# Performance work log

Measured on AMD Instinct MI355X. Metric: run time of the kernel, lower is better.

## Reference

```python
"""Hybrid bidirectional encoder trunk with Hymba-style parallel head groups.

Each of the DEPTH layers applies:
  one combined input projection of the (post-normalised) residual stream whose columns are
  partitioned into a bidirectional chunkwise mLSTM head group and a multi-head latent
  attention (MLA) head group -> per-group transforms -> concat -> one output projection
  -> DeepNorm post-LayerNorm -> gated MLP with a centred depthwise conv (ConvFFN)
  -> DeepNorm post-LayerNorm.
16 learned meta tokens are prepended to every sequence and dropped from the outputs.

Inputs : x_prompt (BATCH, SEQ, D_MODEL), x_sample (DEC_BATCH, DEC_SEQ, D_MODEL), weights.
Outputs: (y_prompt (BATCH, SEQ, D_MODEL), y_sample (DEC_BATCH, DEC_SEQ, D_MODEL)).
"""
import jax, jax.numpy as jnp
from jax import lax

D_MODEL = 2048
BATCH = 4
SEQ = 4096
DEPTH = 4
DEC_BATCH = 8
DEC_SEQ = 4096

N_META = 16
ML_HEADS = 4
ML_HEAD_DIM = 256
ML_WIDTH = ML_HEADS * ML_HEAD_DIM
ML_CHUNK = 64
META_PAD = ML_CHUNK - N_META
N_GATES = 4 * ML_HEADS
I_GATE_BIAS = 0.0
F_GATE_BIAS = 3.0
MLA_HEADS = 8
Q_LORA = 512
KV_LORA = 256
QK_NOPE = 128
QK_ROPE = 64
V_HEAD = 128
MLA_WIDTH = MLA_HEADS * V_HEAD
ROPE_THETA = 10000.0
ATTN_BLOCK = 128
MIX_WIDTH = ML_WIDTH + MLA_WIDTH
IN_COLS = 4 * ML_WIDTH + N_GATES + Q_LORA + KV_LORA + QK_ROPE
IN_SPLITS = (ML_WIDTH, 2 * ML_WIDTH, 3 * ML_WIDTH, 4 * ML_WIDTH,
             4 * ML_WIDTH + N_GATES,
             4 * ML_WIDTH + N_GATES + Q_LORA,
             4 * ML_WIDTH + N_GATES + Q_LORA + KV_LORA)
D_FF = 5632
CONV_W = 3
ALPHA = (2 * DEPTH) ** 0.25
BETA = (8 * DEPTH) ** -0.25
EPS = 1e-5
NEG = -1e30


def _layer_norm(x, g, b):
    xf = x.astype(jnp.float32)
    mu = jnp.mean(xf, axis=-1, keepdims=True)
    var = jnp.mean(jnp.square(xf - mu), axis=-1, keepdims=True)
    y = (xf - mu) * lax.rsqrt(var + EPS) * g.astype(jnp.float32) + b.astype(jnp.float32)
    return y.astype(x.dtype)


def _rms_norm(x, g):
    xf = x.astype(jnp.float32)
    y = xf * lax.rsqrt(jnp.mean(jnp.square(xf), axis=-1, keepdims=True) + EPS) * g.astype(jnp.float32)
    return y.astype(x.dtype)


def _rope_tables(seqlen):
    inv_freq = ROPE_THETA ** (-jnp.arange(0, QK_ROPE, 2, dtype=jnp.float32) / QK_ROPE)
    ang = jnp.arange(seqlen, dtype=jnp.float32)[:, None] * inv_freq[None, :]
    return jnp.cos(ang), jnp.sin(ang)


def _rope(x, cos, sin):
    half = QK_ROPE // 2
    xf = x.astype(jnp.float32)
    x1, x2 = xf[..., :half], xf[..., half:]
    return jnp.concatenate([x1 * cos - x2 * sin, x1 * sin + x2 * cos], axis=-1).astype(x.dtype)


def _mlstm_scan(q, k, v, log_i, log_f):
    bsz, nh, plen, dh = q.shape
    n_chunks = plen // ML_CHUNK

    def to_chunks(a):
        a = a.reshape(a.shape[:2] + (n_chunks, ML_CHUNK) + a.shape[3:])
        return jnp.moveaxis(a, 2, 0)

    lower = jnp.tril(jnp.ones((ML_CHUNK, ML_CHUNK), dtype=bool))

    def step(carry, inp):
        c_state, n_state, m_state = carry
        qc, kc, vc, lic, lfc = inp
        b = jnp.cumsum(lfc, axis=-1)
        d_mat = b[..., :, None] - b[..., None, :] + lic[..., None, :]
        d_mat = jnp.where(lower, d_mat, -jnp.inf)
        m_inter = b + m_state[..., None]
        m_t = jnp.maximum(m_inter, jnp.max(d_mat, axis=-1))
        w_inter = jnp.exp(m_inter - m_t)
        s = jnp.einsum('bhtd,bhsd->bhts', qc, kc) * jnp.exp(d_mat - m_t[..., None])
        num = (w_inter[..., None] * jnp.einsum('bhtd,bhde->bhte', qc, c_state)
               + jnp.einsum('bhts,bhse->bhte', s, vc))
        den = w_inter * jnp.einsum('bhtd,bhd->bht', qc, n_state) + jnp.sum(s, axis=-1)
        h = num / jnp.maximum(jnp.abs(den), jnp.exp(-m_t))[..., None]
        b_last = b[..., -1]
        g = b_last[..., None] - b + lic
        m_new = jnp.maximum(b_last + m_state, jnp.max(g, axis=-1))
        a = jnp.exp(b_last + m_state - m_new)
        w = jnp.exp(g - m_new[..., None])
        c_new = a[..., None, None] * c_state + jnp.einsum('bhs,bhsd,bhse->bhde', w, kc, vc)
        n_new = a[..., None] * n_state + jnp.einsum('bhs,bhsd->bhd', w, kc)
        return (c_new, n_new, m_new), h

    init = (jnp.zeros((bsz, nh, dh, dh), jnp.float32),
            jnp.zeros((bsz, nh, dh), jnp.float32),
            jnp.zeros((bsz, nh), jnp.float32))
    _, h = lax.scan(step, init, (to_chunks(q), to_chunks(k), to_chunks(v),
                                 to_chunks(log_i), to_chunks(log_f)))
    return jnp.moveaxis(h, 0, 2).reshape(bsz, nh, plen, dh)


def _mlstm_group(u_q, u_k, u_v, u_o, u_gate, b_gate, norm_g):
    bsz, seqlen, _ = u_q.shape
    f32 = jnp.float32

    def heads(a):
        return a.astype(f32).reshape(bsz, seqlen, ML_HEADS, ML_HEAD_DIM).transpose(0, 2, 1, 3)

    def pad(a, value=0.0):
        widths = ((0, 0), (0, 0), (META_PAD, 0)) + ((0, 0),) * (a.ndim - 3)
        return jnp.pad(a, widths, constant_values=value)

    def flip(a):
        return jnp.flip(a, axis=2)

    q = pad(heads(u_q))
    k = pad(heads(u_k) * ML_HEAD_DIM ** -0.5)
    v = pad(heads(u_v))
    gates = (u_gate.astype(f32) + b_gate.astype(f32)).transpose(0, 2, 1)
    i_fw, f_fw, i_bw, f_bw = jnp.split(gates, 4, axis=1)
    h_fw = _mlstm_scan(q, k, v, pad(i_fw, NEG), pad(jax.nn.log_sigmoid(f_fw)))
    h_bw = flip(_mlstm_scan(flip(q), flip(k), flip(v),
                            flip(pad(i_bw, NEG)), flip(pad(jax.nn.log_sigmoid(f_bw)))))
    h = (h_fw + h_bw)[:, :, META_PAD:]
    mu = jnp.mean(h, axis=-1, keepdims=True)
    var = jnp.mean(jnp.square(h - mu), axis=-1, keepdims=True)
    h = (h - mu) * lax.rsqrt(var + EPS) * norm_g.astype(f32).reshape(ML_HEADS, 1, ML_HEAD_DIM)
    h = h.transpose(0, 2, 1, 3).reshape(bsz, seqlen, ML_WIDTH)
    return (jax.nn.sigmoid(u_o.astype(f32)) * h).astype(u_o.dtype)


def _mla_group(u_dq, u_dkv, u_kr, q_norm_g, kv_norm_g, w_uq, w_ukv, cos, sin):
    bsz, seqlen, _ = u_dq.shape
    q = (_rms_norm(u_dq, q_norm_g) @ w_uq).reshape(bsz, seqlen, MLA_HEADS, QK_NOPE + QK_ROPE)
    q_nope = q[..., :QK_NOPE]
    q_rope = _rope(q[..., QK_NOPE:], cos[:, None, :], sin[:, None, :])
    kv = (_rms_norm(u_dkv, kv_norm_g) @ w_ukv).reshape(bsz, seqlen, MLA_HEADS, QK_NOPE + V_HEAD)
    k_nope, v = kv[..., :QK_NOPE], kv[..., QK_NOPE:]
    k_rope = _rope(u_kr, cos, sin)
    scale = (QK_NOPE + QK_ROPE) ** -0.5

    def attend(blk):
        qn, qr = blk
        s = (jnp.einsum('bthd,bshd->bhts', qn, k_nope)
             + jnp.einsum('bthd,bsd->bhts', qr, k_rope))
        p = jax.nn.softmax(s.astype(jnp.float32) * scale, axis=-1).astype(v.dtype)
        return jnp.einsum('bhts,bshd->bthd', p, v)

    o_meta = attend((q_nope[:, :N_META], q_rope[:, :N_META]))
    n_real = seqlen - N_META
    n_blocks = n_real // ATTN_BLOCK

    def to_blocks(a):
        a = a[:, N_META:].reshape((bsz, n_blocks, ATTN_BLOCK) + a.shape[2:])
        return jnp.moveaxis(a, 1, 0)

    o_real = lax.map(attend, (to_blocks(q_nope), to_blocks(q_rope)))
    o_real = jnp.moveaxis(o_real, 0, 1).reshape(bsz, n_real, MLA_HEADS, V_HEAD)
    return jnp.concatenate([o_meta, o_real], axis=1).reshape(bsz, seqlen, MLA_WIDTH)


def _dwconv(g, w, b):
    seqlen = g.shape[1]
    half = CONV_W // 2
    gp = jnp.pad(g, ((0, 0), (half, half), (0, 0)))
    out = gp[:, 0:seqlen] * w[0]
    for j in range(1, CONV_W):
        out = out + gp[:, j:j + seqlen] * w[j]
    return out + b


def _layer(h, cos, sin, w_in, b_gate, ml_norm_g, q_norm_g, kv_norm_g, w_uq, w_ukv, w_out,
           ln1_g, ln1_b, w_up, conv_w, conv_b, w_down, ln2_g, ln2_b):
    u = h @ w_in
    u_q, u_k, u_v, u_o, u_gate, u_dq, u_dkv, u_kr = jnp.split(u, IN_SPLITS, axis=-1)
    mix = jnp.concatenate([
        _mlstm_group(u_q, u_k, u_v, u_o, u_gate, b_gate, ml_norm_g),
        _mla_group(u_dq, u_dkv, u_kr, q_norm_g, kv_norm_g, w_uq, w_ukv, cos, sin),
    ], axis=-1) @ w_out
    h = _layer_norm(ALPHA * h + mix, ln1_g, ln1_b)
    gate, val = jnp.split(h @ w_up, 2, axis=-1)
    ffn = (jax.nn.silu(_dwconv(gate, conv_w, conv_b)) * val) @ w_down
    return _layer_norm(ALPHA * h + ffn, ln2_g, ln2_b)


def _trunk(x, meta_tokens, params):
    bsz = x.shape[0]
    meta = jnp.broadcast_to(meta_tokens.astype(x.dtype)[None], (bsz, N_META, D_MODEL))
    h = jnp.concatenate([meta, x], axis=1)
    cos, sin = _rope_tables(h.shape[1])
    for l in range(DEPTH):
        h = _layer(h, cos, sin, *[p[l] for p in params])
    return h[:, N_META:]


def setup_inputs(seed: int = 0) -> dict:
    key = jax.random.key(seed)
    ks = jax.random.split(key, 24)

    def nrm(k, shape, scale):
        return jax.random.normal(k, shape, jnp.float32) * scale

    gate_offset = jnp.repeat(jnp.array([I_GATE_BIAS, F_GATE_BIAS, I_GATE_BIAS, F_GATE_BIAS],
                                       jnp.float32), ML_HEADS)
    return {
        'x_prompt': nrm(ks[0], (BATCH, SEQ, D_MODEL), 1.0),
        'x_sample': nrm(ks[1], (DEC_BATCH, DEC_SEQ, D_MODEL), 1.0),
        'meta_tokens': nrm(ks[2], (N_META, D_MODEL), 1.0),
        'w_in': nrm(ks[3], (DEPTH, D_MODEL, IN_COLS), D_MODEL ** -0.5),
        'b_gates': gate_offset + nrm(ks[4], (DEPTH, N_GATES), 0.1),
        'ml_norm_g': 1.0 + nrm(ks[5], (DEPTH, ML_WIDTH), 0.02),
        'q_norm_g': 1.0 + nrm(ks[6], (DEPTH, Q_LORA), 0.02),
        'kv_norm_g': 1.0 + nrm(ks[7], (DEPTH, KV_LORA), 0.02),
        'w_uq': nrm(ks[8], (DEPTH, Q_LORA, MLA_HEADS * (QK_NOPE + QK_ROPE)), Q_LORA ** -0.5),
        'w_ukv': nrm(ks[9], (DEPTH, KV_LORA, MLA_HEADS * (QK_NOPE + V_HEAD)), KV_LORA ** -0.5),
        'w_out': nrm(ks[10], (DEPTH, MIX_WIDTH, D_MODEL), MIX_WIDTH ** -0.5 * BETA),
        'ln1_g': 1.0 + nrm(ks[11], (DEPTH, D_MODEL), 0.02),
        'ln1_b': nrm(ks[12], (DEPTH, D_MODEL), 0.02),
        'w_up': nrm(ks[13], (DEPTH, D_MODEL, 2 * D_FF), D_MODEL ** -0.5),
        'conv_w': nrm(ks[14], (DEPTH, CONV_W, D_FF), CONV_W ** -0.5),
        'conv_b': nrm(ks[15], (DEPTH, D_FF), 0.02),
        'w_down': nrm(ks[16], (DEPTH, D_FF, D_MODEL), D_FF ** -0.5 * BETA),
        'ln2_g': 1.0 + nrm(ks[17], (DEPTH, D_MODEL), 0.02),
        'ln2_b': nrm(ks[18], (DEPTH, D_MODEL), 0.02),
    }


def reference(x_prompt, x_sample, meta_tokens, w_in, b_gates, ml_norm_g, q_norm_g, kv_norm_g,
              w_uq, w_ukv, w_out, ln1_g, ln1_b, w_up, conv_w, conv_b, w_down, ln2_g, ln2_b):
    params = (w_in, b_gates, ml_norm_g, q_norm_g, kv_norm_g, w_uq, w_ukv, w_out,
              ln1_g, ln1_b, w_up, conv_w, conv_b, w_down, ln2_g, ln2_b)
    y_prompt = _trunk(x_prompt, meta_tokens, params)
    y_sample = _trunk(x_sample, meta_tokens, params)
    return (y_prompt, y_sample)
```

## Files before the change

kernel.hip:

```cpp
#include <hip/hip_runtime.h>
#include <cstdio>
#include <cstdint>

#define LAS __attribute__((address_space(3)))
#define GAS __attribute__((address_space(1)))
typedef float f32x2 __attribute__((ext_vector_type(2)));
typedef float f32x8 __attribute__((ext_vector_type(8)));
typedef float f32x16 __attribute__((ext_vector_type(16)));
typedef unsigned u32x2 __attribute__((ext_vector_type(2)));
typedef short s16x4 __attribute__((ext_vector_type(4)));
typedef __bf16 bf16x2v __attribute__((ext_vector_type(2)));

constexpr int DM = 2048, NSEQ = 12, LREAL = 4096, NMETA = 16, DEPTH = 4;
constexpr int NMAIN = NSEQ * LREAL;
constexpr int MROW0 = NMAIN;
constexpr int NTOK = NMAIN + NSEQ * NMETA;
constexpr int NPAN = 193, TP = NPAN * 256;
constexpr int PMETA = 192;
constexpr int INC = 4944, NIN = 5120;
constexpr int DFF = 5632, NUP = 2 * DFF;
constexpr int MLW = 1024, NQ = 1536, NKV = 2048;
constexpr float ALPHA = 1.681792830507429f;
constexpr float EPS = 1e-5f;
constexpr float NEGBIG = -1e30f;

constexpr size_t MiB = 1u << 20;
constexpr size_t WS_CTL = 0, CTL_BYTES = 1 * MiB;
constexpr size_t WS_COS = 1 * MiB;
constexpr size_t WS_SIN = WS_COS + (size_t)4112 * 32 * 4;
constexpr size_t WS_PAR = 2 * MiB + 128 * 1024;
constexpr int PO_BG = 0, PO_MLG = PO_BG + DEPTH * 16, PO_QG = PO_MLG + DEPTH * 1024, PO_KVG = PO_QG + DEPTH * 512, PO_L1G = PO_KVG + DEPTH * 256, PO_L1B = PO_L1G + DEPTH * 2048,
              PO_CW = PO_L1B + DEPTH * 2048, PO_CB = PO_CW + DEPTH * 3 * 5632, PO_L2G = PO_CB + DEPTH * 5632, PO_L2B = PO_L2G + DEPTH * 2048, PO_ONE = PO_L2B + DEPTH * 2048, PO_ZERO = PO_ONE + 2048, PO_END = PO_ZERO + 2048;
static_assert(WS_PAR + (size_t)PO_END * 4 <= 3 * MiB && WS_PAR >= 1 * MiB + 2 * 4112 * 32 * 4, "PAR block placement");
constexpr size_t WS_WIN = 3 * MiB;
constexpr size_t WS_WUQ = WS_WIN + (size_t)NIN * DM * 2;
constexpr size_t WS_WUKV = WS_WUQ + (size_t)NQ * 512 * 2;
constexpr size_t WS_WOUT = WS_WUKV + (size_t)NKV * 256 * 2;
constexpr size_t WS_WUP = WS_WOUT + (size_t)DM * DM * 2;
constexpr size_t WS_WDN = WS_WUP + (size_t)NUP * DM * 2;
constexpr size_t WS_STAT1 = WS_WDN + (size_t)DM * DFF * 2;
constexpr size_t WS_STAT2 = WS_CTL + 512 * 1024;
constexpr size_t WS_H = 100 * MiB;
constexpr size_t WS_HB = WS_H + (size_t)TP * DM * 4;
constexpr size_t WS_R = WS_HB + (size_t)TP * DM * 2;
constexpr size_t WS_UQKVO = WS_R;
constexpr size_t WS_UDQ = WS_UQKVO + (size_t)TP * 4096 * 2;
constexpr size_t WS_UDKV = WS_UDQ + (size_t)TP * 512 * 2;
constexpr size_t WS_GATES = WS_UDKV + (size_t)TP * 256 * 2;
constexpr size_t WS_MKV = WS_GATES + (size_t)TP * 16 * 4;
constexpr size_t WS_KR = WS_MKV + (size_t)TP * NKV * 2;
constexpr size_t WS_RSTD = WS_KR + (size_t)TP * 64 * 2;
constexpr size_t WS_END_A = WS_RSTD + (size_t)TP * 2 * 4;
constexpr size_t WS_ACT = WS_R;
constexpr size_t WS_END_B = WS_ACT + (size_t)TP * DFF * 2;
constexpr size_t WS_NEED = (WS_END_A > WS_END_B ? WS_END_A : WS_END_B);
static_assert(WS_STAT1 + (size_t)TP * 8 <= WS_H && WS_STAT2 + (size_t)TP * 8 <= WS_CTL + CTL_BYTES, "weights and row statistics fit below H");
constexpr size_t DO_HSUM = 0;
constexpr size_t DO_MQ = DO_HSUM + (size_t)TP * MLW * 4;
constexpr size_t DO_GP = 340 * MiB;
constexpr size_t DO_SIDE = 0;
constexpr size_t DO_GVM = 32 * MiB;
static_assert(DO_MQ + (size_t)TP * NQ * 2 <= DO_GP && DO_GP + (size_t)96 * 65 * 200 * 4 <= (size_t)NMAIN * DM * 4 && (size_t)192 * 6 * DFF * 4 <= DO_GVM && DO_GVM + (size_t)256 * NUP * 2 <= (size_t)NMAIN * DM * 4, "d_out scratch fits");
constexpr int CW_BAR = 4096;

constexpr int RING_BYTES = 131072;
// ... 119 lines not shown
                    *(u32x4*)(MQ + (size_t)row * NQ + col0) = pack8(v0, v1); } }
    }
};
__device__ __forceinline__ void resid_ln_tile(float* __restrict__ Cw, const float* __restrict__ Cr, const float* __restrict__ st, const float* __restrict__ g, const float* __restrict__ b,
                                              int ldc, float alpha, const f32x4 (&acc)[2][2][4][2], int row0, int col0) {
    asm volatile("" ::: "memory");
#pragma unroll
    for (int ai = 0; ai < 2; ++ai)
#pragma unroll
        for (int bj = 0; bj < 2; ++bj) {
            f32x4 gv[2], bv[2], hv[4][2]; f32x2 ms[4];
#pragma unroll
            for (int n = 0; n < 2; ++n) { gv[n] = *(const f32x4*)(g + col0 + bj * HALF + n * 16) * alpha; bv[n] = *(const f32x4*)(b + col0 + bj * HALF + n * 16) * alpha; }
#pragma unroll
            for (int m = 0; m < 4; ++m) { const int row = row0 + ai * HALF + m * 16; ms[m] = *(const f32x2*)(st + (size_t)row * 2);
#pragma unroll
                for (int n = 0; n < 2; ++n) hv[m][n] = *(const f32x4*)(Cr + (size_t)row * ldc + col0 + bj * HALF + n * 16); }
#pragma unroll
            for (int m = 0; m < 4; ++m) { const int row = row0 + ai * HALF + m * 16;
#pragma unroll
                for (int n = 0; n < 2; ++n) *(f32x4*)(Cw + (size_t)row * ldc + col0 + bj * HALF + n * 16) = (hv[m][n] - ms[m][0]) * ms[m][1] * gv[n] + bv[n] + acc[ai][bj][m][n]; }
        }
}
struct EpiResidLn {
    static constexpr bool PERM = false, AFTER_DRAIN = false;
    float* C; int ldc; float alpha; const float* st; const float* g; const float* b;
    __device__ __forceinline__ void operator()(const f32x4 (&acc)[2][2][4][2], const Unit& u, int wr, int wc, int fr, int fq) const {
        resid_ln_tile(this->C, this->C, this->st, this->g, this->b, this->ldc, this->alpha, acc, u.pm * BM + wr * 64 + fr, u.pn * BM + wc * 32 + 4 * fq);
    }
};
struct EpiAtomic {
    static constexpr bool PERM = false, AFTER_DRAIN = false;
    float* C; int ldc;
    __device__ __forceinline__ void operator()(const f32x4 (&acc)[2][2][4][2], const Unit& u, int wr, int wc, int fr, int fq) const {
        const int row0 = u.pm * BM + wr * 64 + fr, col0 = u.pn * BM + wc * 32 + 4 * fq;
#pragma unroll
        for (int ai = 0; ai < 2; ++ai)
#pragma unroll
            for (int m = 0; m < 4; ++m) { float* rowp = C + (size_t)(row0 + ai * HALF + m * 16) * ldc + col0;
#pragma unroll
                for (int bj = 0; bj < 2; ++bj)
#pragma unroll
                    for (int n = 0; n < 2; ++n) { float* p = rowp + bj * HALF + n * 16;
#pragma unroll
                        for (int e = 0; e < 4; ++e) unsafeAtomicAdd(p + e, acc[ai][bj][m][n][e]); } }
    }
};

__device__ __forceinline__ float dpp_ror1(float x) { return __int_as_float(__builtin_amdgcn_mov_dpp(__float_as_int(x), 0x121, 0xf, 0xf, false)); }
__device__ __forceinline__ float dpp_ror15(float x) { return __int_as_float(__builtin_amdgcn_mov_dpp(__float_as_int(x), 0x12f, 0xf, 0xf, false)); }
struct EpiFfn {
    static constexpr bool PERM = true, AFTER_DRAIN = false;
    bf16_t* ACT; float* SIDE; bf16_t* GVM; const float *cw, *cb; PG8_LAS float* X;
    __device__ __forceinline__ void operator()(const f32x4 (&acc)[2][2][4][2], const Unit& u, int wr_in, int wc_in, int fr_in, int fq_in) const {
        int fr = fr_in, fq = fq_in, wr = wr_in, wc = wc_in; asm volatile("" : "+v"(fr), "+v"(fq), "+s"(wr), "+s"(wc));
        const int cj = wc * 32 + 8 * fq, c0 = u.pn * 128 + cj;
        if (u.pm == PMETA) {
#pragma unroll
            for (int ai = 0; ai < 2; ++ai)
#pragma unroll
                for (int m = 0; m < 4; ++m) { bf16_t* rowp = GVM + (size_t)(ai * HALF + wr * 64 + m * 16 + fr) * NUP + c0;
                    *(u32x4*)rowp = pack8(acc[ai][0][m][0], acc[ai][0][m][1]); *(u32x4*)(rowp + DFF) = pack8(acc[ai][1][m][0], acc[ai][1][m][1]); }
            return;
        }
        f32x4 w0[2], w1[2], w2[2], bb[2];
#pragma unroll
        for (int n = 0; n < 2; ++n) { w0[n] = *(const f32x4*)(cw + c0 + 4 * n); w1[n] = *(const f32x4*)(cw + DFF + c0 + 4 * n); w2[n] = *(const f32x4*)(cw + 2 * DFF + c0 + 4 * n); bb[n] = *(const f32x4*)(cb + c0 + 4 * n); }
#pragma unroll
// ... 294 lines not shown
    for (int i = F.bx * 512 + F.tid; i < 4112 * 32; i += F.G * 512) { const int pos = i >> 5, f = i & 31;
        const float inv = powf(10000.0f, -(float)(2 * f) / 64.0f); const float ang = (float)pos * inv; float s, c; sincosf(ang, &s, &c); COS[i] = c; SIN[i] = s; }
    { float* PAR = (float*)(ws + WS_PAR); const int gt = F.bx * 512 + F.tid, nt = F.G * 512;
      for (int i = gt; i < DEPTH * 16; i += nt) PAR[PO_BG + i] = uptr(pt, 4)[i];
      for (int i = gt; i < DEPTH * 1024; i += nt) PAR[PO_MLG + i] = uptr(pt, 5)[i];
      for (int i = gt; i < DEPTH * 512; i += nt) PAR[PO_QG + i] = uptr(pt, 6)[i];
      for (int i = gt; i < DEPTH * 256; i += nt) PAR[PO_KVG + i] = uptr(pt, 7)[i];
      for (int i = gt; i < 2048; i += nt) { PAR[PO_ONE + i] = 1.f; PAR[PO_ZERO + i] = 0.f; }
      { float* ST2 = (float*)(ws + WS_STAT2); for (int i = gt; i < TP; i += nt) { ST2[2 * i] = 0.f; ST2[2 * i + 1] = 1.f; } }
      for (int i = gt; i < DEPTH * 2048; i += nt) { PAR[PO_L1G + i] = uptr(pt, 11)[i]; PAR[PO_L1B + i] = uptr(pt, 12)[i]; PAR[PO_L2G + i] = uptr(pt, 17)[i]; PAR[PO_L2B + i] = uptr(pt, 18)[i]; }
      for (int i = gt; i < DEPTH * 3 * 5632; i += nt) PAR[PO_CW + i] = uptr(pt, 14)[i];
      for (int i = gt; i < DEPTH * 5632; i += nt) PAR[PO_CB + i] = uptr(pt, 15)[i]; }
    float* H = (float*)(ws + WS_H); bf16_t* HB = (bf16_t*)(ws + WS_HB);
    const float* xp = uptr(pt, 0); const float* xs = uptr(pt, 1); const float* mt = uptr(pt, 2);
    for (int row0 = F.gw; row0 < TP; row0 += 2 * F.ngw) {
        f32x4 v[2][8];
#pragma unroll
        for (int r = 0; r < 2; ++r) { const int row = row0 + r * F.ngw; const float* src = nullptr;
            if (row < 4 * LREAL) src = xp + (size_t)row * DM; else if (row < NMAIN) src = xs + (size_t)(row - 4 * LREAL) * DM; else if (row < NTOK) src = mt + (size_t)((row - NMAIN) & 15) * DM;
#pragma unroll
            for (int j = 0; j < 8; ++j) { v[r][j] = (f32x4){0.f, 0.f, 0.f, 0.f}; if (src) v[r][j] = ((const f32x4*)src)[F.lane + 64 * j]; } }
#pragma unroll
        for (int r = 0; r < 2; ++r) { const int row = row0 + r * F.ngw; if (row < TP) {
            f32x4* hd = (f32x4*)(H + (size_t)row * DM) + F.lane; u32x2* bd = (u32x2*)(HB + (size_t)row * DM) + F.lane;
#pragma unroll
            for (int j = 0; j < 8; ++j) { const f32x4 x = v[r][j]; hd[64 * j] = row >= NMAIN ? x * ALPHA : x;
                u32x2 w; w.x = pk2(x[0], x[1]); w.y = pk2(x[2], x[3]); bd[64 * j] = w; } } }
    }
}

__device__ __forceinline__ void ln_one(const f32x4 (&vin)[8], int row, int lane, float* __restrict__ Hw, bf16_t* __restrict__ HB, const float* __restrict__ g, const float* __restrict__ b, float* __restrict__ ST, float* __restrict__ out) {
    f32x4 v[8]; float s = 0.f;
#pragma unroll
    for (int j = 0; j < 8; ++j) { v[j] = vin[j]; s += (v[j][0] + v[j][1]) + (v[j][2] + v[j][3]); }
    const float mean = wave_sum(s) * (1.f / DM); float q = 0.f;
#pragma unroll
    for (int j = 0; j < 8; ++j) { v[j] = v[j] - mean; q += (v[j][0] * v[j][0] + v[j][1] * v[j][1]) + (v[j][2] * v[j][2] + v[j][3] * v[j][3]); }
    const float rstd = rsqrtf(wave_sum(q) * (1.f / DM) + EPS);
    if (lane == 0) { f32x2 ms = {mean, rstd}; *(f32x2*)(ST + (size_t)row * 2) = ms; }
    u32x2* bd = (u32x2*)(HB + (size_t)row * DM) + lane; f32x4* hp = (f32x4*)(Hw + (size_t)row * DM) + lane;
#pragma unroll
    for (int j = 0; j < 8; ++j) { const f32x4 gg = ((const f32x4*)g)[lane + 64 * j], bb = ((const f32x4*)b)[lane + 64 * j]; const f32x4 y = v[j] * rstd * gg + bb;
        u32x2 w; w.x = pk2(y[0], y[1]); w.y = pk2(y[2], y[3]); bd[64 * j] = w;
        if (row >= NMAIN) hp[64 * j] = y * ALPHA;
        else if (out) ((f32x4*)(out + (size_t)row * DM))[lane + 64 * j] = y; }
}
__device__ __forceinline__ void ln_rows(const Frame& F, float* H, bf16_t* HB, const float* g, const float* b, float* ST, float* out) {
    const float* __restrict__ Hr = H;
    for (int row = F.gw; row < TP; row += 2 * F.ngw) {
        const int row2 = row + F.ngw; const bool two = row2 < TP;
        f32x4 va[8], vb[8];
#pragma unroll
        for (int j = 0; j < 8; ++j) va[j] = ((const f32x4*)(Hr + (size_t)row * DM))[F.lane + 64 * j];
#pragma unroll
        for (int j = 0; j < 8; ++j) vb[j] = two ? ((const f32x4*)(Hr + (size_t)row2 * DM))[F.lane + 64 * j] : (f32x4){0.f, 0.f, 0.f, 0.f};
        ln_one(va, row, F.lane, H, HB, g, b, ST, out);
        if (two) ln_one(vb, row2, F.lane, H, HB, g, b, ST, out);
    }
}

__device__ __forceinline__ void rstd_rows(const Frame& F, const bf16_t* UDQ, const bf16_t* UDKV, float* RSTD) {
    for (int row = F.gw; row < TP; row += F.ngw) {
        const u32x4 a = ((const u32x4*)(UDQ + (size_t)row * 512))[F.lane]; float s = 0.f;
#pragma unroll
        for (int j = 0; j < 4; ++j) { const float x = bf_lo(a[j]), y = bf_hi(a[j]); s += x * x + y * y; }
        float t = 0.f;
        if (F.lane < 32) { const u32x4 c = ((const u32x4*)(UDKV + (size_t)row * 256))[F.lane];
#pragma unroll
            for (int j = 0; j < 4; ++j) { const float x = bf_lo(c[j]), y = bf_hi(c[j]); t += x * x + y * y; } }
        s = wave_sum(s); t = wave_sum(t);
        if (F.lane == 0) { RSTD[(size_t)row * 2] = rsqrtf(s * (1.f / 512.f) + EPS); RSTD[(size_t)row * 2 + 1] = rsqrtf(t * (1.f / 256.f) + EPS); }
    }
}

__device__ __forceinline__ void mlstm_finalize(const Frame& F, int gw0, int ngw0, const float* HSUM, const bf16_t* UQKVO, const float* ng, bf16_t* MIX) {
    for (int row = gw0; row < TP; row += ngw0) {
#pragma unroll
        for (int j = 0; j < 4; ++j) {
            f32x4 v = ((const f32x4*)(HSUM + (size_t)row * MLW + 256 * j))[F.lane];
            const float mean = wave_sum((v[0] + v[1]) + (v[2] + v[3])) * (1.f / 256.f); v = v - mean;
// ... 425 lines not shown
#define REP_UP 1
#endif
__global__ void __launch_bounds__(512, 2) fwd_kernel(Params P, unsigned char* ws_arg, unsigned char* out_arg) {
    extern __shared__ __attribute__((aligned(16))) unsigned char lds_raw[];
    Frame F;
    F.lds = (LAS unsigned char*)lds_raw;
    F.tid = threadIdx.x; F.lane = F.tid & 63; F.wave = __builtin_amdgcn_readfirstlane(F.tid >> 6);
    F.G = GRID; F.bx = blockIdx.x; F.vcu = (F.bx % 8) * (GRID / 8) + F.bx / 8;
    F.gw = F.vcu * 8 + F.wave; F.ngw = F.G * 8;
    { unsigned char* ws0 = ws_arg;
      for (int u = F.tid; u < (LDS_BYTES - MISC_OFF) / 4; u += 512) ((LAS unsigned*)(F.lds + MISC_OFF))[u] = 0u;
      __syncthreads();
      (void)ws0; }
    LAS unsigned long long* ptab = (LAS unsigned long long*)(F.lds + MISC_OFF + 64);
    if (F.tid == 0) {
#pragma unroll
        for (int k = 0; k < 19; ++k) ptab[k] = (unsigned long long)(uintptr_t)P.in[k]; }
    __syncthreads();
    XcdBarrier bar = xcd_barrier_post((unsigned*)(ws_arg + WS_CTL) + CW_BAR, (volatile LAS unsigned*)(F.lds + MISC_OFF));
    LAS float* sc = (LAS float*)(F.lds + MISC_OFF + 1024);
#define BXL() ({ int b__ = F.bx; asm volatile("" : "+s"(b__)); b__; })
#define PFRAME() Frame Fp = F; { int t_ = threadIdx.x; asm volatile("" : "+v"(t_)); Fp.tid = t_; Fp.lane = t_ & 63; int b_ = BXL(); Fp.bx = b_; Fp.vcu = (b_ % 8) * (GRID / 8) + b_ / 8; Fp.gw = Fp.vcu * 8 + Fp.wave; }
#define WSB() ({ GAS unsigned char* w__ = (GAS unsigned char*)ws_arg; asm volatile("" : "+s"(w__)); (unsigned char*)w__; })
#define DOB() ({ GAS unsigned char* w__ = (GAS unsigned char*)out_arg; asm volatile("" : "+s"(w__)); (unsigned char*)w__; })

    { unsigned char* ws = WSB(); prologue(F, ws, ptab); convert_weights(F, ws, ptab, 0); }
    xcd_barrier(bar);

    for (int l = 0; l < DEPTH; ++l) {
        { unsigned char* ws = WSB();
          pg8::Gemm g{(bf16_t*)(ws + WS_HB), (bf16_t*)(ws + WS_WIN), TP, NIN, DM, DM}; pg8::PanelOrder S; S.init(NPAN, 0, 0, 0, NIN, F.G, BXL());
          pg8::EpiWin E{(bf16_t*)(ws + WS_UQKVO), (bf16_t*)(ws + WS_UDQ), (bf16_t*)(ws + WS_UDKV), (bf16_t*)(ws + WS_KR), (float*)(ws + WS_GATES), (const float*)(ws + WS_COS), (const float*)(ws + WS_SIN)};
#if PHM & 2
          pg8::gemm_phase<pg8::EpiWin, pg8::PanelOrder, true, true>(F.lds, g, S, E);
#endif
        }
#if REP_WIN > 1
        __syncthreads();
        { unsigned char* ws = WSB();
          pg8::Gemm g{(bf16_t*)(ws + WS_HB), (bf16_t*)(ws + WS_WIN), TP, NIN, DM, DM}; pg8::PanelOrder S; S.init(NPAN, 0, 0, 0, NIN, F.G, BXL());
          pg8::EpiWin E{(bf16_t*)(ws + WS_UQKVO), (bf16_t*)(ws + WS_UDQ), (bf16_t*)(ws + WS_UDKV), (bf16_t*)(ws + WS_KR), (float*)(ws + WS_GATES), (const float*)(ws + WS_COS), (const float*)(ws + WS_SIN)};
          pg8::gemm_phase<pg8::EpiWin, pg8::PanelOrder, true, true>(F.lds, g, S, E);
        }
#endif
        xcd_barrier(bar);
        { unsigned char* ws = WSB(); unsigned char* dob = DOB(); PFRAME(); rstd_rows(Fp, (bf16_t*)(ws + WS_UDQ), (bf16_t*)(ws + WS_UDKV), (float*)(ws + WS_RSTD));
          ml::gate_prep(Fp.gw, Fp.ngw, Fp.lane, (const float*)(ws + WS_GATES), (const float*)(ws + WS_PAR) + PO_BG + l * 16, (float*)(dob + DO_GP)); }
#if REP_SMALL > 1
        { unsigned char* ws = WSB(); unsigned char* dob = DOB(); PFRAME(); rstd_rows(Fp, (bf16_t*)(ws + WS_UDQ), (bf16_t*)(ws + WS_UDKV), (float*)(ws + WS_RSTD));
          ml::gate_prep(Fp.gw, Fp.ngw, Fp.lane, (const float*)(ws + WS_GATES), (const float*)(ws + WS_PAR) + PO_BG + l * 16, (float*)(dob + DO_GP)); }
#endif
        xcd_barrier(bar);
        if (F.bx >= 192) {
        { unsigned char* ws = WSB(); unsigned char* dob = DOB();
          pg8::Gemm g{(bf16_t*)(ws + WS_UDQ), (bf16_t*)(ws + WS_WUQ), TP, NQ, 512, 512}; pg8::PanelOrder S; S.init(NPAN, 0, 0, 0, NQ, GRID - 192, BXL() - 192);
          pg8::EpiQ E{(bf16_t*)(dob + DO_MQ), (const float*)(ws + WS_RSTD), (const float*)(ws + WS_COS), (const float*)(ws + WS_SIN)};
#if PHM & 4
// ... 5 lines not shown
          pg8::EpiBf16G E{(bf16_t*)(ws + WS_MKV), NKV, (const float*)(ws + WS_RSTD) + 1, 0, -1, 0};
#if PHM & 8
          pg8::gemm_phase<pg8::EpiBf16G, pg8::PanelOrder, true, true>(F.lds, g, S, E);
#endif
        }
        } else {
#ifndef NO_ML
        for (int rep_ = 0; rep_ < REP_ML; ++rep_)
        { unsigned char* ws = WSB(); unsigned char* dob = DOB();
          ml::mlstm_phase(BXL(), (const bf16_t*)(ws + WS_UQKVO), (const float*)(dob + DO_GP), (float*)(dob + DO_HSUM), F.lds, sc); }
#endif
        }
        xcd_barrier(bar);
        { unsigned char* ws = WSB(); unsigned char* dob = DOB(); PFRAME();
          if (Fp.vcu >= 96) mlstm_finalize(Fp, (Fp.vcu - 96) * 8 + Fp.wave, (GRID - 96) * 8, (const float*)(dob + DO_HSUM), (const bf16_t*)(ws + WS_UQKVO), (const float*)(ws + WS_PAR) + PO_MLG + l * MLW, (bf16_t*)(ws + WS_HB)); }
#ifndef NO_ATTN
        for (int rep_ = 0; rep_ < REP_ATTN; ++rep_)
        { unsigned char* ws = WSB(); unsigned char* dob = DOB();
          att::attn_phase(({ int b__ = BXL(); (b__ % 8) * (GRID / 8) + b__ / 8; }), (const bf16_t*)(dob + DO_MQ), (const bf16_t*)(ws + WS_MKV), (const bf16_t*)(ws + WS_KR), (bf16_t*)(ws + WS_HB), (LAS char*)F.lds); }
#endif
        xcd_barrier(bar);
        { unsigned char* ws = WSB();
          pg8::Gemm g{(bf16_t*)(ws + WS_HB), (bf16_t*)(ws + WS_WOUT), TP, DM, DM, DM}; pg8::PanelOrder S; S.init(192, 0, 0, 0, DM, F.G, BXL());
          pg8::EpiResidLn E{(float*)(ws + WS_H), DM, ALPHA, (const float*)(ws + WS_STAT2), (const float*)(ws + WS_PAR) + (l > 0 ? PO_L2G + (l - 1) * DM : PO_ONE), (const float*)(ws + WS_PAR) + (l > 0 ? PO_L2B + (l - 1) * DM : PO_ZERO)};
#if PHM & 16
          pg8::gemm_phase<pg8::EpiResidLn, pg8::PanelOrder, true, true>(F.lds, g, S, E);
#endif
        }
        { unsigned char* ws = WSB();
          pg8::Gemm g{(bf16_t*)(ws + WS_HB), (bf16_t*)(ws + WS_WOUT), TP, DM, DM / 4, DM}; pg8::SplitOrder S; S.init(PMETA, DM, 4, F.G, BXL());
          pg8::EpiAtomic E{(float*)(ws + WS_H), DM};
#if PHM & 16
          pg8::gemm_phase<pg8::EpiAtomic, pg8::SplitOrder, true, true>(F.lds, g, S, E);
#endif
        }
        xcd_barrier(bar);
        { unsigned char* ws = WSB(); PFRAME(); ln_rows(Fp, (float*)(ws + WS_H), (bf16_t*)(ws + WS_HB), (const float*)(ws + WS_PAR) + PO_L1G + l * DM, (const float*)(ws + WS_PAR) + PO_L1B + l * DM, (float*)(ws + WS_STAT1), nullptr); }
        xcd_barrier(bar);
        { unsigned char* ws = WSB(); unsigned char* dob = DOB();
          pg8::Gemm g{(bf16_t*)(ws + WS_HB), (bf16_t*)(ws + WS_WUP), TP, NUP, DM, DM}; pg8::PanelOrder S; S.init(NPAN, 0, 0, 0, NUP, F.G, BXL());
          pg8::EpiFfn E{(bf16_t*)(ws + WS_ACT), (float*)(dob + DO_SIDE), (bf16_t*)(dob + DO_GVM), (const float*)(ws + WS_PAR) + PO_CW + (size_t)l * 3 * DFF, (const float*)(ws + WS_PAR) + PO_CB + (size_t)l * DFF, (LAS float*)(F.lds + MISC_OFF + 8192)};
#if PHM & 32
          pg8::gemm_phase<pg8::EpiFfn, pg8::PanelOrder, true, true>(F.lds, g, S, E);
#if REP_UP > 1
          __syncthreads(); pg8::gemm_phase<pg8::EpiFfn, pg8::PanelOrder, true, true>(F.lds, g, S, E);
#endif
#endif
        }
        xcd_barrier(bar);
        { unsigned char* ws = WSB(); unsigned char* dob = DOB(); PFRAME();
          ffn_fixup(Fp, (const float*)(dob + DO_SIDE), (const bf16_t*)(dob + DO_GVM), (bf16_t*)(ws + WS_ACT), (const float*)(ws + WS_PAR) + PO_CW + (size_t)l * 3 * DFF, (const float*)(ws + WS_PAR) + PO_CB + (size_t)l * DFF); }
#if REP_SMALL > 1
        { unsigned char* ws = WSB(); unsigned char* dob = DOB(); PFRAME();
          ffn_fixup(Fp, (const float*)(dob + DO_SIDE), (const bf16_t*)(dob + DO_GVM), (bf16_t*)(ws + WS_ACT), (const float*)(ws + WS_PAR) + PO_CW + (size_t)l * 3 * DFF, (const float*)(ws + WS_PAR) + PO_CB + (size_t)l * DFF); }
#endif
        xcd_barrier(bar);
        { unsigned char* ws = WSB();
          pg8::Gemm g{(bf16_t*)(ws + WS_ACT), (bf16_t*)(ws + WS_WDN), TP, DM, DFF, DFF}; pg8::PanelOrder S; S.init(192, 0, 0, 0, DM, F.G, BXL());
          pg8::EpiResidLn E{(float*)(ws + WS_H), DM, ALPHA, (const float*)(ws + WS_STAT1), (const float*)(ws + WS_PAR) + PO_L1G + l * DM, (const float*)(ws + WS_PAR) + PO_L1B + l * DM};
#if PHM & 64
          pg8::gemm_phase<pg8::EpiResidLn, pg8::PanelOrder, true, true>(F.lds, g, S, E);
#endif
        }
        { unsigned char* ws = WSB();
          pg8::Gemm g{(bf16_t*)(ws + WS_ACT), (bf16_t*)(ws + WS_WDN), TP, DM, DFF / 11, DFF}; pg8::SplitOrder S; S.init(PMETA, DM, 11, F.G, BXL());
          pg8::EpiAtomic E{(float*)(ws + WS_H), DM};
#if PHM & 64
          pg8::gemm_phase<pg8::EpiAtomic, pg8::SplitOrder, true, true>(F.lds, g, S, E);
#endif
        }
        xcd_barrier(bar);
        { unsigned char* ws = WSB(); unsigned char* dob = DOB();
          PFRAME(); ln_rows(Fp, (float*)(ws + WS_H), (bf16_t*)(ws + WS_HB), (const float*)(ws + WS_PAR) + PO_L2G + l * DM, (const float*)(ws + WS_PAR) + PO_L2B + l * DM, (float*)(ws + WS_STAT2), l == DEPTH - 1 ? (float*)dob : nullptr); }
        if (l + 1 < DEPTH) { unsigned char* ws = WSB(); PFRAME(); convert_weights(Fp, ws, ptab, l + 1); }
#if REP_CONV > 1
        if (l + 1 < DEPTH) { __syncthreads(); unsigned char* ws = WSB(); PFRAME(); convert_weights(Fp, ws, ptab, l + 1); }
#endif
        xcd_barrier(bar);
    }
}

extern "C" void kernel_launch(void* const* d_in, const int* in_sizes, int n_in, void* d_out, int out_size, void* d_ws, size_t ws_size, hipStream_t stream) {
    static int grid = 0;
    if (grid == 0) {
        if (n_in != 19 || out_size != NMAIN * DM || ws_size < WS_NEED) { fprintf(stderr, "kernel_launch: unexpected shapes (n_in %d out %d ws %zu need %zu)\n", n_in, out_size, ws_size, (size_t)WS_NEED); grid = -1; return; }
        int dev = 0, cus = 0;
        if (hipGetDevice(&dev) != hipSuccess || hipDeviceGetAttribute(&cus, hipDeviceAttributeMultiprocessorCount, dev) != hipSuccess) { grid = -1; return; }
        if (hipFuncSetAttribute((const void*)fwd_kernel, hipFuncAttributeMaxDynamicSharedMemorySize, LDS_BYTES) != hipSuccess) { fprintf(stderr, "kernel_launch: hipFuncSetAttribute failed\n"); grid = -1; return; }
        int per_cu = 0;
        if (hipOccupancyMaxActiveBlocksPerMultiprocessor(&per_cu, (const void*)fwd_kernel, 512, LDS_BYTES) != hipSuccess || per_cu < 1) { fprintf(stderr, "kernel_launch: occupancy query says %d blocks per CU\n", per_cu); (void)hipGetLastError(); grid = -1; return; }
        if (cus < GRID) { fprintf(stderr, "kernel_launch: needs %d CUs, device has %d\n", GRID, cus); grid = -1; return; }
        grid = GRID;
    }
    if (grid < 0) return;
    (void)hipMemsetAsync((char*)d_ws + WS_CTL, 0, CTL_BYTES, stream);
    Params p{};
// ... 4 lines not shown
```

Before: 26.84 ms.

## Store main-row residual stream in bf16 and replace meta-row atomics with partial buffers

The residual stream H for the main token rows is now kept as bf16, written in place over the front half of the old f32 buffer. The out-projection and down-projection epilogues now read and write bf16, and the LayerNorm pass reads bf16 rows. The split-K meta-row GEMMs write per-split partial tiles into a scratch region rather than doing float atomics, and those partials are summed inside the LayerNorm pass. This halves residual-stream traffic and removes atomic contention, but residual accumulation in bf16 loses precision across layers. An optional launch-stagger macro is also added but is off by default.

```diff
diff --git a/kernel.hip b/kernel.hip
--- a/kernel.hip
+++ b/kernel.hip
@@ -41,6 +41,8 @@
 constexpr size_t WS_STAT1 = WS_WDN + (size_t)DM * DFF * 2;
 constexpr size_t WS_STAT2 = WS_CTL + 512 * 1024;
 constexpr size_t WS_H = 100 * MiB;
+constexpr size_t WS_PART = WS_H + 208 * MiB;
+static_assert((size_t)NMAIN * DM * 2 <= 208 * MiB && 208 * MiB + (size_t)11 * 256 * DM * 4 <= (size_t)NMAIN * DM * 4, "PART sits between the bf16 rows and the f32 meta rows of H");
 constexpr size_t WS_HB = WS_H + (size_t)TP * DM * 4;
 constexpr size_t WS_R = WS_HB + (size_t)TP * DM * 2;
 constexpr size_t WS_UQKVO = WS_R;
@@ -206,28 +208,45 @@
                 for (int n = 0; n < 2; ++n) *(f32x4*)(Cw + (size_t)row * ldc + col0 + bj * HALF + n * 16) = (hv[m][n] - ms[m][0]) * ms[m][1] * gv[n] + bv[n] + acc[ai][bj][m][n]; }
         }
 }
+__device__ __forceinline__ void resid_ln_tile_bf(bf16_t* __restrict__ Cw, const bf16_t* __restrict__ Cr, const float* __restrict__ st, const float* __restrict__ g, const float* __restrict__ b,
+                                                 int ldc, float alpha, const f32x4 (&acc)[2][2][4][2], int row0, int col0) {
+    asm volatile("" ::: "memory");
+#pragma unroll
+    for (int ai = 0; ai < 2; ++ai)
+#pragma unroll
+        for (int bj = 0; bj < 2; ++bj) {
+            f32x4 gv[2], bv[2]; u32x4 hv[4]; f32x2 ms[4];
+#pragma unroll
+            for (int n = 0; n < 2; ++n) { gv[n] = *(const f32x4*)(g + col0 + bj * HALF + n * 4) * alpha; bv[n] = *(const f32x4*)(b + col0 + bj * HALF + n * 4) * alpha; }
+#pragma unroll
+            for (int m = 0; m < 4; ++m) { const int row = row0 + ai * HALF + m * 16; ms[m] = *(const f32x2*)(st + (size_t)row * 2);
+                hv[m] = *(const u32x4*)(Cr + (size_t)row * ldc + col0 + bj * HALF); }
+#pragma unroll
+            for (int m = 0; m < 4; ++m) { const int row = row0 + ai * HALF + m * 16;
+                const f32x4 h0 = {bf_lo(hv[m].x), bf_hi(hv[m].x), bf_lo(hv[m].y), bf_hi(hv[m].y)}, h1 = {bf_lo(hv[m].z), bf_hi(hv[m].z), bf_lo(hv[m].w), bf_hi(hv[m].w)};
+                *(u32x4*)(Cw + (size_t)row * ldc + col0 + bj * HALF) = pack8((h0 - ms[m][0]) * ms[m][1] * gv[0] + bv[0] + acc[ai][bj][m][0], (h1 - ms[m][0]) * ms[m][1] * gv[1] + bv[1] + acc[ai][bj][m][1]); }
+        }
+}
 struct EpiResidLn {
+    static constexpr bool PERM = true, AFTER_DRAIN = false;
+    bf16_t* C; int ldc; float alpha; const float* st; const float* g; const float* b;
+    __device__ __forceinline__ void operator()(const f32x4 (&acc)[2][2][4][2], const Unit& u, int wr, int wc, int fr, int fq) const {
+        resid_ln_tile_bf(this->C, this->C, this->st, this->g, this->b, this->ldc, this->alpha, acc, u.pm * BM + wr * 64 + fr, u.pn * BM + wc * 32 + 8 * fq);
+    }
+};
+struct EpiPart {
     static constexpr bool PERM = false, AFTER_DRAIN = false;
-    float* C; int ldc; float alpha; const float* st; const float* g; const float* b;
+    float* P; int ldc;
     __device__ __forceinline__ void operator()(const f32x4 (&acc)[2][2][4][2], const Unit& u, int wr, int wc, int fr, int fq) const {
-        resid_ln_tile(this->C, this->C, this->st, this->g, this->b, this->ldc, this->alpha, acc, u.pm * BM + wr * 64 + fr, u.pn * BM + wc * 32 + 4 * fq);
-    }
-};
-struct EpiAtomic {
-    static constexpr bool PERM = false, AFTER_DRAIN = false;
-    float* C; int ldc;
-    __device__ __forceinline__ void operator()(const f32x4 (&acc)[2][2][4][2], const Unit& u, int wr, int wc, int fr, int fq) const {
-        const int row0 = u.pm * BM + wr * 64 + fr, col0 = u.pn * BM + wc * 32 + 4 * fq;
+        const int row0 = u.kk * BM + wr * 64 + fr, col0 = u.pn * BM + wc * 32 + 4 * fq;
 #pragma unroll
         for (int ai = 0; ai < 2; ++ai)
 #pragma unroll
-            for (int m = 0; m < 4; ++m) { float* rowp = C + (size_t)(row0 + ai * HALF + m * 16) * ldc + col0;
+            for (int m = 0; m < 4; ++m) { float* rowp = P + (size_t)(row0 + ai * HALF + m * 16) * ldc + col0;
 #pragma unroll
                 for (int bj = 0; bj < 2; ++bj)
 #pragma unroll
-                    for (int n = 0; n < 2; ++n) { float* p = rowp + bj * HALF + n * 16;
-#pragma unroll
-                        for (int e = 0; e < 4; ++e) unsafeAtomicAdd(p + e, acc[ai][bj][m][n][e]); } }
+                    for (int n = 0; n < 2; ++n) *(f32x4*)(rowp + bj * HALF + n * 16) = acc[ai][bj][m][n]; }
     }
 };
 
@@ -568,14 +587,16 @@
             for (int j = 0; j < 8; ++j) { v[r][j] = (f32x4){0.f, 0.f, 0.f, 0.f}; if (src) v[r][j] = ((const f32x4*)src)[F.lane + 64 * j]; } }
 #pragma unroll
         for (int r = 0; r < 2; ++r) { const int row = row0 + r * F.ngw; if (row < TP) {
-            f32x4* hd = (f32x4*)(H + (size_t)row * DM) + F.lane; u32x2* bd = (u32x2*)(HB + (size_t)row * DM) + F.lane;
-#pragma unroll
-            for (int j = 0; j < 8; ++j) { const f32x4 x = v[r][j]; hd[64 * j] = row >= NMAIN ? x * ALPHA : x;
-                u32x2 w; w.x = pk2(x[0], x[1]); w.y = pk2(x[2], x[3]); bd[64 * j] = w; } } }
-    }
-}
-
-__device__ __forceinline__ void ln_one(const f32x4 (&vin)[8], int row, int lane, float* __restrict__ Hw, bf16_t* __restrict__ HB, const float* __restrict__ g, const float* __restrict__ b, float* __restrict__ ST, float* __restrict__ out) {
+            f32x4* hd = (f32x4*)(H + (size_t)row * DM) + F.lane; u32x2* bd = (u32x2*)(HB + (size_t)row * DM) + F.lane; u32x2* hb = (u32x2*)((bf16_t*)H + (size_t)row * DM) + F.lane;
+#pragma unroll
+            for (int j = 0; j < 8; ++j) { const f32x4 x = v[r][j];
+                u32x2 w; w.x = pk2(x[0], x[1]); w.y = pk2(x[2], x[3]); bd[64 * j] = w;
+                if (row >= NMAIN) hd[64 * j] = x * ALPHA;
+                else hb[64 * j] = w; } } }
+    }
+}
+
+__device__ __forceinline__ void ln_one(const f32x4 (&vin)[8], int row, int lane, float* __restrict__ Hw, bf16_t* __restrict__ HB, const float* __restrict__ g, const float* __restrict__ b, float* __restrict__ ST) {
     f32x4 v[8]; float s = 0.f;
 #pragma unroll
     for (int j = 0; j < 8; ++j) { v[j] = vin[j]; s += (v[j][0] + v[j][1]) + (v[j][2] + v[j][3]); }
@@ -588,20 +609,47 @@
 #pragma unroll
     for (int j = 0; j < 8; ++j) { const f32x4 gg = ((const f32x4*)g)[lane + 64 * j], bb = ((const f32x4*)b)[lane + 64 * j]; const f32x4 y = v[j] * rstd * gg + bb;
         u32x2 w; w.x = pk2(y[0], y[1]); w.y = pk2(y[2], y[3]); bd[64 * j] = w;
-        if (row >= NMAIN) hp[64 * j] = y * ALPHA;
-        else if (out) ((f32x4*)(out + (size_t)row * DM))[lane + 64 * j] = y; }
-}
-__device__ __forceinline__ void ln_rows(const Frame& F, float* H, bf16_t* HB, const float* g, const float* b, float* ST, float* out) {
-    const float* __restrict__ Hr = H;
-    for (int row = F.gw; row < TP; row += 2 * F.ngw) {
-        const int row2 = row + F.ngw; const bool two = row2 < TP;
-        f32x4 va[8], vb[8];
-#pragma unroll
-        for (int j = 0; j < 8; ++j) va[j] = ((const f32x4*)(Hr + (size_t)row * DM))[F.lane + 64 * j];
-#pragma unroll
-        for (int j = 0; j < 8; ++j) vb[j] = two ? ((const f32x4*)(Hr + (size_t)row2 * DM))[F.lane + 64 * j] : (f32x4){0.f, 0.f, 0.f, 0.f};
-        ln_one(va, row, F.lane, H, HB, g, b, ST, out);
-        if (two) ln_one(vb, row2, F.lane, H, HB, g, b, ST, out);
+        hp[64 * j] = y * ALPHA; }
+}
+__device__ __forceinline__ void ln_one_bf(const u32x4 (&vin)[4], int row, int lane, bf16_t* __restrict__ HB, const float* __restrict__ g, const float* __restrict__ b, float* __restrict__ ST, float* __restrict__ out) {
+    f32x4 v[8]; float s = 0.f;
+#pragma unroll
+    for (int j = 0; j < 4; ++j) { v[2 * j] = (f32x4){bf_lo(vin[j].x), bf_hi(vin[j].x), bf_lo(vin[j].y), bf_hi(vin[j].y)}; v[2 * j + 1] = (f32x4){bf_lo(vin[j].z), bf_hi(vin[j].z), bf_lo(vin[j].w), bf_hi(vin[j].w)}; }
+#pragma unroll
+    for (int j = 0; j < 8; ++j) s += (v[j][0] + v[j][1]) + (v[j][2] + v[j][3]);
+    const float mean = wave_sum(s) * (1.f / DM); float q = 0.f;
+#pragma unroll
+    for (int j = 0; j < 8; ++j) { v[j] = v[j] - mean; q += (v[j][0] * v[j][0] + v[j][1] * v[j][1]) + (v[j][2] * v[j][2] + v[j][3] * v[j][3]); }
+    const float rstd = rsqrtf(wave_sum(q) * (1.f / DM) + EPS);
+    if (lane == 0) { f32x2 ms = {mean, rstd}; *(f32x2*)(ST + (size_t)row * 2) = ms; }
+    u32x4* bd = (u32x4*)(HB + (size_t)row * DM) + lane;
+#pragma unroll
+    for (int j = 0; j < 4; ++j) { const int c4 = 2 * (lane + 64 * j);
+        const f32x4 y0 = v[2 * j] * rstd * ((const f32x4*)g)[c4] + ((const f32x4*)b)[c4], y1 = v[2 * j + 1] * rstd * ((const f32x4*)g)[c4 + 1] + ((const f32x4*)b)[c4 + 1];
+        bd[64 * j] = pg8::pack8(y0, y1);
+        if (out) { f32x4* op = (f32x4*)(out + (size_t)row * DM) + c4; op[0] = y0; op[1] = y1; } }
+}
+__device__ __forceinline__ void ln_rows(const Frame& F, float* H, bf16_t* HB, const float* g, const float* b, float* ST, float* out, const float* PART, int nk) {
+    const bf16_t* __restrict__ Hr = (const bf16_t*)H;
+    for (int row = F.gw; row < NMAIN; row += 2 * F.ngw) {
+        const int row2 = row + F.ngw;
+        u32x4 va[4], vb[4];
+#pragma unroll
+        for (int j = 0; j < 4; ++j) va[j] = ((const u32x4*)(Hr + (size_t)row * DM))[F.lane + 64 * j];
+#pragma unroll
+        for (int j = 0; j < 4; ++j) vb[j] = ((const u32x4*)(Hr + (size_t)row2 * DM))[F.lane + 64 * j];
+        ln_one_bf(va, row, F.lane, HB, g, b, ST, out);
+        ln_one_bf(vb, row2, F.lane, HB, g, b, ST, out);
+    }
+    if (F.gw < TP - NMAIN) {
+        const int row = NMAIN + F.gw; const float* __restrict__ Hm = H; f32x4 va[8];
+#pragma unroll
+        for (int j = 0; j < 8; ++j) va[j] = ((const f32x4*)(Hm + (size_t)row * DM))[F.lane + 64 * j];
+        for (int k = 0; k < nk; ++k) {
+            const float* __restrict__ pp = PART + ((size_t)k * 256 + F.gw) * DM;
+#pragma unroll
+            for (int j = 0; j < 8; ++j) va[j] += ((const f32x4*)pp)[F.lane + 64 * j]; }
+        ln_one(va, row, F.lane, H, HB, g, b, ST);
     }
 }
 
@@ -1073,6 +1121,14 @@
 #define BXL() ({ int b__ = F.bx; asm volatile("" : "+s"(b__)); b__; })
 #define PFRAME() Frame Fp = F; { int t_ = threadIdx.x; asm volatile("" : "+v"(t_)); Fp.tid = t_; Fp.lane = t_ & 63; int b_ = BXL(); Fp.bx = b_; Fp.vcu = (b_ % 8) * (GRID / 8) + b_ / 8; Fp.gw = Fp.vcu * 8 + Fp.wave; }
 #define WSB() ({ GAS unsigned char* w__ = (GAS unsigned char*)ws_arg; asm volatile("" : "+s"(w__)); (unsigned char*)w__; })
+#ifndef STAG_N
+#define STAG_N 1
+#endif
+#ifdef STAG_ON
+#define STAGGER() do { int s__ = (BXL() * 37) & 255; for (int i__ = 0; i__ < s__; ++i__) __builtin_amdgcn_s_sleep(STAG_N); } while (0)
+#else
+#define STAGGER() do {} while (0)
+#endif
 #define DOB() ({ GAS unsigned char* w__ = (GAS unsigned char*)out_arg; asm volatile("" : "+s"(w__)); (unsigned char*)w__; })
 
     { unsigned char* ws = WSB(); prologue(F, ws, ptab); convert_weights(F, ws, ptab, 0); }
@@ -1083,7 +1139,7 @@
           pg8::Gemm g{(bf16_t*)(ws + WS_HB), (bf16_t*)(ws + WS_WIN), TP, NIN, DM, DM}; pg8::PanelOrder S; S.init(NPAN, 0, 0, 0, NIN, F.G, BXL());
           pg8::EpiWin E{(bf16_t*)(ws + WS_UQKVO), (bf16_t*)(ws + WS_UDQ), (bf16_t*)(ws + WS_UDKV), (bf16_t*)(ws + WS_KR), (float*)(ws + WS_GATES), (const float*)(ws + WS_COS), (const float*)(ws + WS_SIN)};
 #if PHM & 2
-          pg8::gemm_phase<pg8::EpiWin, pg8::PanelOrder, true, true>(F.lds, g, S, E);
+          STAGGER(); pg8::gemm_phase<pg8::EpiWin, pg8::PanelOrder, true, true>(F.lds, g, S, E);
 #endif
         }
 #if REP_WIN > 1
@@ -1135,26 +1191,26 @@
         xcd_barrier(bar);
         { unsigned char* ws = WSB();
           pg8::Gemm g{(bf16_t*)(ws + WS_HB), (bf16_t*)(ws + WS_WOUT), TP, DM, DM, DM}; pg8::PanelOrder S; S.init(192, 0, 0, 0, DM, F.G, BXL());
-          pg8::EpiResidLn E{(float*)(ws + WS_H), DM, ALPHA, (const float*)(ws + WS_STAT2), (const float*)(ws + WS_PAR) + (l > 0 ? PO_L2G + (l - 1) * DM : PO_ONE), (const float*)(ws + WS_PAR) + (l > 0 ? PO_L2B + (l - 1) * DM : PO_ZERO)};
+          pg8::EpiResidLn E{(bf16_t*)(ws + WS_H), DM, ALPHA, (const float*)(ws + WS_STAT2), (const float*)(ws + WS_PAR) + (l > 0 ? PO_L2G + (l - 1) * DM : PO_ONE), (const float*)(ws + WS_PAR) + (l > 0 ? PO_L2B + (l - 1) * DM : PO_ZERO)};
 #if PHM & 16
-          pg8::gemm_phase<pg8::EpiResidLn, pg8::PanelOrder, true, true>(F.lds, g, S, E);
+          STAGGER(); pg8::gemm_phase<pg8::EpiResidLn, pg8::PanelOrder, true, true>(F.lds, g, S, E);
 #endif
         }
         { unsigned char* ws = WSB();
           pg8::Gemm g{(bf16_t*)(ws + WS_HB), (bf16_t*)(ws + WS_WOUT), TP, DM, DM / 4, DM}; pg8::SplitOrder S; S.init(PMETA, DM, 4, F.G, BXL());
-          pg8::EpiAtomic E{(float*)(ws + WS_H), DM};
+          pg8::EpiPart E{(float*)(ws + WS_PART), DM};
 #if PHM & 16
-          pg8::gemm_phase<pg8::EpiAtomic, pg8::SplitOrder, true, true>(F.lds, g, S, E);
+          pg8::gemm_phase<pg8::EpiPart, pg8::SplitOrder, true, true>(F.lds, g, S, E);
 #endif
         }
         xcd_barrier(bar);
-        { unsigned char* ws = WSB(); PFRAME(); ln_rows(Fp, (float*)(ws + WS_H), (bf16_t*)(ws + WS_HB), (const float*)(ws + WS_PAR) + PO_L1G + l * DM, (const float*)(ws + WS_PAR) + PO_L1B + l * DM, (float*)(ws + WS_STAT1), nullptr); }
+        { unsigned char* ws = WSB(); PFRAME(); ln_rows(Fp, (float*)(ws + WS_H), (bf16_t*)(ws + WS_HB), (const float*)(ws + WS_PAR) + PO_L1G + l * DM, (const float*)(ws + WS_PAR) + PO_L1B + l * DM, (float*)(ws + WS_STAT1), nullptr, (const float*)(ws + WS_PART), 4); }
         xcd_barrier(bar);
         { unsigned char* ws = WSB(); unsigned char* dob = DOB();
           pg8::Gemm g{(bf16_t*)(ws + WS_HB), (bf16_t*)(ws + WS_WUP), TP, NUP, DM, DM}; pg8::PanelOrder S; S.init(NPAN, 0, 0, 0, NUP, F.G, BXL());
           pg8::EpiFfn E{(bf16_t*)(ws + WS_ACT), (float*)(dob + DO_SIDE), (bf16_t*)(dob + DO_GVM), (const float*)(ws + WS_PAR) + PO_CW + (size_t)l * 3 * DFF, (const float*)(ws + WS_PAR) + PO_CB + (size_t)l * DFF, (LAS float*)(F.lds + MISC_OFF + 8192)};
 #if PHM & 32
-          pg8::gemm_phase<pg8::EpiFfn, pg8::PanelOrder, true, true>(F.lds, g, S, E);
+          STAGGER(); pg8::gemm_phase<pg8::EpiFfn, pg8::PanelOrder, true, true>(F.lds, g, S, E);
 #if REP_UP > 1
           __syncthreads(); pg8::gemm_phase<pg8::EpiFfn, pg8::PanelOrder, true, true>(F.lds, g, S, E);
 #endif
@@ -1170,21 +1226,21 @@
         xcd_barrier(bar);
         { unsigned char* ws = WSB();
           pg8::Gemm g{(bf16_t*)(ws + WS_ACT), (bf16_t*)(ws + WS_WDN), TP, DM, DFF, DFF}; pg8::PanelOrder S; S.init(192, 0, 0, 0, DM, F.G, BXL());
-          pg8::EpiResidLn E{(float*)(ws + WS_H), DM, ALPHA, (const float*)(ws + WS_STAT1), (const float*)(ws + WS_PAR) + PO_L1G + l * DM, (const float*)(ws + WS_PAR) + PO_L1B + l * DM};
+          pg8::EpiResidLn E{(bf16_t*)(ws + WS_H), DM, ALPHA, (const float*)(ws + WS_STAT1), (const float*)(ws + WS_PAR) + PO_L1G + l * DM, (const float*)(ws + WS_PAR) + PO_L1B + l * DM};
 #if PHM & 64
-          pg8::gemm_phase<pg8::EpiResidLn, pg8::PanelOrder, true, true>(F.lds, g, S, E);
+          STAGGER(); pg8::gemm_phase<pg8::EpiResidLn, pg8::PanelOrder, true, true>(F.lds, g, S, E);
 #endif
         }
         { unsigned char* ws = WSB();
           pg8::Gemm g{(bf16_t*)(ws + WS_ACT), (bf16_t*)(ws + WS_WDN), TP, DM, DFF / 11, DFF}; pg8::SplitOrder S; S.init(PMETA, DM, 11, F.G, BXL());
-          pg8::EpiAtomic E{(float*)(ws + WS_H), DM};
+          pg8::EpiPart E{(float*)(ws + WS_PART), DM};
 #if PHM & 64
-          pg8::gemm_phase<pg8::EpiAtomic, pg8::SplitOrder, true, true>(F.lds, g, S, E);
+          pg8::gemm_phase<pg8::EpiPart, pg8::SplitOrder, true, true>(F.lds, g, S, E);
 #endif
         }
         xcd_barrier(bar);
         { unsigned char* ws = WSB(); unsigned char* dob = DOB();
-          PFRAME(); ln_rows(Fp, (float*)(ws + WS_H), (bf16_t*)(ws + WS_HB), (const float*)(ws + WS_PAR) + PO_L2G + l * DM, (const float*)(ws + WS_PAR) + PO_L2B + l * DM, (float*)(ws + WS_STAT2), l == DEPTH - 1 ? (float*)dob : nullptr); }
+          PFRAME(); ln_rows(Fp, (float*)(ws + WS_H), (bf16_t*)(ws + WS_HB), (const float*)(ws + WS_PAR) + PO_L2G + l * DM, (const float*)(ws + WS_PAR) + PO_L2B + l * DM, (float*)(ws + WS_STAT2), l == DEPTH - 1 ? (float*)dob : nullptr, (const float*)(ws + WS_PART), 11); }
         if (l + 1 < DEPTH) { unsigned char* ws = WSB(); PFRAME(); convert_weights(Fp, ws, ptab, l + 1); }
 #if REP_CONV > 1
         if (l + 1 < DEPTH) { __syncthreads(); unsigned char* ws = WSB(); PFRAME(); convert_weights(Fp, ws, ptab, l + 1); }
```

Result: faster. 25.98 ms (-3.2%).
